# Performance work log

Measured on AMD Instinct MI355X. Metric: run time of the kernel, lower is better.

## Reference

```python
"""Hybrid decoder trunk: DEPTH post-norm (DeepNorm) layers, each = parallel gated token mixer + dense SwiGLU.

Token mixer (all branches read the same residual-stream input, ONE combined input projection,
per-branch D_MODEL-wide projections, per-channel sigmoid gates, ONE output projection):
  A: Griffin/Hawk recurrent branch: width-4 causal depthwise conv -> RG-LRU (associative scan), times GeLU gate branch
  B: sliding-window (128) grouped-query attention with learned per-head sinks, NoPE, banded blocks
  C: LongNet-style dilated causal attention, (window, dilation) = (128,1), (512,4), (2048,16), keys gathered by
     stride, outputs of the three patterns combined by their softmax denominators, NoPE
Channel mixer: dense SwiGLU FFN.
Input x: (BATCH, SEQ, D_MODEL) float32. Output: (BATCH, SEQ, D_MODEL).
"""
import math
import jax, jax.numpy as jnp
from jax import lax
import numpy as np

D_MODEL = 1024
BATCH = 16
SEQ = 2048
DEPTH = 4

HEAD_DIM = 64
N_BRANCHES = 3
LRU_W = D_MODEL
LRU_BLOCKS = D_MODEL // HEAD_DIM
LRU_BLOCK_W = LRU_W // LRU_BLOCKS
CONV_WIDTH = 4
LRU_C = 8.0
SWA_HEADS = D_MODEL // HEAD_DIM
SWA_KV_HEADS = SWA_HEADS // 4
SWA_GROUP = SWA_HEADS // SWA_KV_HEADS
SWA_WINDOW = 128
DIL_HEADS = D_MODEL // HEAD_DIM
DIL_CONFIGS = ((128, 1), (512, 4), (2048, 16))
FF_HIDDEN = int(math.ceil(8 * D_MODEL / 3 / 256) * 256)
DEEPNORM_ALPHA = (2.0 * DEPTH) ** 0.25
DEEPNORM_BETA = (8.0 * DEPTH) ** -0.25
LN_EPS = 1e-5
NEG_INF = -1e30
IN_WIDTHS = (LRU_W, LRU_W,
             SWA_HEADS * HEAD_DIM, SWA_KV_HEADS * HEAD_DIM, SWA_KV_HEADS * HEAD_DIM,
             DIL_HEADS * HEAD_DIM, DIL_HEADS * HEAD_DIM, DIL_HEADS * HEAD_DIM,
             N_BRANCHES * D_MODEL)
IN_WIDTH = sum(IN_WIDTHS)
BRANCH_W = D_MODEL


def layer_norm(x, g, b):
    xf = x.astype(jnp.float32)
    mu = jnp.mean(xf, axis=-1, keepdims=True)
    var = jnp.mean(jnp.square(xf - mu), axis=-1, keepdims=True)
    y = (xf - mu) * lax.rsqrt(var + LN_EPS)
    return (y * g.astype(jnp.float32) + b.astype(jnp.float32)).astype(x.dtype)


def banded_window_attention(q, k, v, window, sink=None):
    """Causal sliding-window attention over distances 0..window, in banded blocks of `window` queries.
    q: (B, L, Hk, G, Dh); k, v: (B, L, Hk, Dh); sink: optional (Hk*G,) logits.
    Returns o: (B, L, Hk, G, Dh) and log-sum-exp (B, L, Hk, G) (sink included in the denominator)."""
    bsz, L, hk, g, dh = q.shape
    blk = window
    nb = -(-L // blk)
    pad = nb * blk - L
    if pad:
        q = jnp.pad(q, ((0, 0), (0, pad), (0, 0), (0, 0), (0, 0)))
        k = jnp.pad(k, ((0, 0), (0, pad), (0, 0), (0, 0)))
        v = jnp.pad(v, ((0, 0), (0, pad), (0, 0), (0, 0)))
    qb = q.reshape(bsz, nb, blk, hk, g, dh)
    kb = k.reshape(bsz, nb, blk, hk, dh)
    vb = v.reshape(bsz, nb, blk, hk, dh)

    def with_prev(t):
        prev = jnp.pad(t[:, :-1], ((0, 0), (1, 0), (0, 0), (0, 0), (0, 0)))
        return jnp.concatenate([prev, t], axis=2)

    kk = with_prev(kb)
    vv = with_prev(vb)
    s = jnp.einsum('bnqhgd,bnkhd->bhgnqk', qb, kk,
                   preferred_element_type=jnp.float32) * (dh ** -0.5)
    qi = jnp.arange(blk)[:, None]
    kj = jnp.arange(2 * blk)[None, :]
    rel = qi + blk - kj
    key_exists = (jnp.arange(nb)[:, None, None] > 0) | (kj[None] >= blk)
    mask = (rel >= 0)[None] & (rel <= window)[None] & key_exists
    s = jnp.where(mask, s, NEG_INF)
    m = jnp.max(s, axis=-1)
    if sink is not None:
        sink_b = sink.astype(jnp.float32).reshape(hk, g, 1, 1)
        m = jnp.maximum(m, sink_b)
    p = jnp.exp(s - m[..., None])
    denom = jnp.sum(p, axis=-1)
    if sink is not None:
        denom = denom + jnp.exp(sink_b - m)
    o = jnp.einsum('bhgnqk,bnkhd->bnqhgd', p.astype(vv.dtype), vv,
                   preferred_element_type=jnp.float32)
    den_t = jnp.transpose(denom, (0, 3, 4, 1, 2))
    lse_t = jnp.transpose(m + jnp.log(denom), (0, 3, 4, 1, 2))
    o = (o / den_t[..., None]).reshape(bsz, nb * blk, hk, g, dh)[:, :L]
    lse = lse_t.reshape(bsz, nb * blk, hk, g)[:, :L]
    return o.astype(q.dtype), lse


def dilated_attention(q, k, v):
    """LongNet-style causal dilated attention. q, k, v: (B, S, H, Dh) -> (B, S, H, Dh).
    For (window, d): query t attends to t, t-d, t-2d, ..., t-window. Keys are gathered by stride d
    (positions with equal t mod d form a subsequence), giving a width window//d sliding window there."""
    bsz, S, H, dh = q.shape
    outs, lses = [], []
    for window, dil in DIL_CONFIGS:
        Ls = S // dil

        def to_sub(t):
            return t.reshape(bsz, Ls, dil, H, dh).transpose(0, 2, 1, 3, 4).reshape(bsz * dil, Ls, H, dh)

        o, lse = banded_window_attention(to_sub(q)[:, :, :, None], to_sub(k), to_sub(v), window // dil)
        o = o[:, :, :, 0].reshape(bsz, dil, Ls, H, dh).transpose(0, 2, 1, 3, 4).reshape(bsz, S, H, dh)
        lse = lse[:, :, :, 0].reshape(bsz, dil, Ls, H).transpose(0, 2, 1, 3).reshape(bsz, S, H)
        outs.append(o)
        lses.append(lse)
    w = jax.nn.softmax(jnp.stack(lses, axis=0), axis=0)
    o = jnp.sum(w[..., None] * jnp.stack(outs, axis=0).astype(jnp.float32), axis=0)
    return o.astype(q.dtype)


def rglru_branch(xr, gate_in, conv_w, conv_b, w_rg, b_rg, w_ig, b_ig, lru_lambda):
    """Griffin recurrent branch. xr, gate_in: (B, S, LRU_W) -> (B, S, LRU_W)."""
    bsz, S, W = xr.shape
    xp = jnp.pad(xr, ((0, 0), (CONV_WIDTH - 1, 0), (0, 0)))
    xc = sum(xp[:, j:j + S] * conv_w[j] for j in range(CONV_WIDTH)) + conv_b
    xh = xc.reshape(bsz, S, LRU_BLOCKS, LRU_BLOCK_W)
    r = jax.nn.sigmoid(jnp.einsum('bshi,hij->bshj', xh, w_rg).reshape(bsz, S, W) + b_rg)
    i = jax.nn.sigmoid(jnp.einsum('bshi,hij->bshj', xh, w_ig).reshape(bsz, S, W) + b_ig)
    log_a = -LRU_C * r.astype(jnp.float32) * jax.nn.softplus(-lru_lambda.astype(jnp.float32))
    a = jnp.exp(log_a)
    mult = jnp.sqrt(-jnp.expm1(2.0 * log_a))
    b = mult * (i * xc).astype(jnp.float32)

    def combine(e1, e2):
        a1, b1 = e1
        a2, b2 = e2
        return a1 * a2, a2 * b1 + b2

    _, h = lax.associative_scan(combine, (a, b), axis=1)
    return (h.astype(xr.dtype) * jax.nn.gelu(gate_in))


def hybrid_mixer(x, w_in, conv_w, conv_b, w_rg, b_rg, w_ig, b_ig, lru_lambda, sinks, w_branch, w_out):
    bsz, S, D = x.shape
    proj = x @ w_in
    split_at = list(np.cumsum(IN_WIDTHS)[:-1])
    lru_x, lru_gate, qb, kb, vb, qc, kc, vc, gates = jnp.split(proj, split_at, axis=-1)
    y_a = rglru_branch(lru_x, lru_gate, conv_w, conv_b, w_rg, b_rg, w_ig, b_ig, lru_lambda)
    o_b, _ = banded_window_attention(qb.reshape(bsz, S, SWA_KV_HEADS, SWA_GROUP, HEAD_DIM),
                                     kb.reshape(bsz, S, SWA_KV_HEADS, HEAD_DIM),
                                     vb.reshape(bsz, S, SWA_KV_HEADS, HEAD_DIM),
                                     SWA_WINDOW, sinks)
    y_b = o_b.reshape(bsz, S, SWA_HEADS * HEAD_DIM)
    y_c = dilated_attention(qc.reshape(bsz, S, DIL_HEADS, HEAD_DIM),
                            kc.reshape(bsz, S, DIL_HEADS, HEAD_DIM),
                            vc.reshape(bsz, S, DIL_HEADS, HEAD_DIM)).reshape(bsz, S, DIL_HEADS * HEAD_DIM)
    ys = jnp.stack([y_a, y_b, y_c], axis=2)
    branch = jnp.einsum('bsnc,ncd->bsnd', ys, w_branch)
    merged = jnp.sum(jax.nn.sigmoid(gates.reshape(bsz, S, N_BRANCHES, D)) * branch, axis=2)
    return merged @ w_out


def swiglu(x, w_ffn_in, w_ffn_out):
    h1, h3 = jnp.split(x @ w_ffn_in, 2, axis=-1)
    return (jax.nn.silu(h1) * h3) @ w_ffn_out


def setup_inputs(seed: int = 0) -> dict:
    key = jax.random.key(seed)
    ks = jax.random.split(key, 20)
    f32 = jnp.float32

    def nrm(k, shape, scale):
        return jax.random.normal(k, shape, f32) * scale

    u = jax.random.uniform(ks[7], (DEPTH, LRU_W), f32, 0.9, 0.999)
    return {
        "x": jax.random.normal(ks[0], (BATCH, SEQ, D_MODEL), f32),
        "w_in": nrm(ks[1], (DEPTH, D_MODEL, IN_WIDTH), D_MODEL ** -0.5),
        "conv_w": nrm(ks[2], (DEPTH, CONV_WIDTH, LRU_W), CONV_WIDTH ** -0.5),
        "conv_b": nrm(ks[3], (DEPTH, LRU_W), 0.02),
        "w_rg": nrm(ks[4], (DEPTH, LRU_BLOCKS, LRU_BLOCK_W, LRU_BLOCK_W), LRU_BLOCK_W ** -0.5),
        "b_rg": nrm(ks[5], (DEPTH, LRU_W), 0.02),
        "w_ig": nrm(ks[6], (DEPTH, LRU_BLOCKS, LRU_BLOCK_W, LRU_BLOCK_W), LRU_BLOCK_W ** -0.5),
        "b_ig": nrm(ks[8], (DEPTH, LRU_W), 0.02),
        "lru_lambda": jnp.log(u / (1.0 - u)),
        "sinks": nrm(ks[9], (DEPTH, SWA_HEADS), 0.5),
        "w_branch": nrm(ks[10], (DEPTH, N_BRANCHES, BRANCH_W, D_MODEL), DEEPNORM_BETA * BRANCH_W ** -0.5),
        "w_out": nrm(ks[11], (DEPTH, D_MODEL, D_MODEL), DEEPNORM_BETA * D_MODEL ** -0.5),
        "ln1_g": 1.0 + nrm(ks[12], (DEPTH, D_MODEL), 0.02),
        "ln1_b": nrm(ks[13], (DEPTH, D_MODEL), 0.02),
        "w_ffn_in": nrm(ks[14], (DEPTH, D_MODEL, 2 * FF_HIDDEN), DEEPNORM_BETA * D_MODEL ** -0.5),
        "w_ffn_out": nrm(ks[15], (DEPTH, FF_HIDDEN, D_MODEL), DEEPNORM_BETA * FF_HIDDEN ** -0.5),
        "ln2_g": 1.0 + nrm(ks[16], (DEPTH, D_MODEL), 0.02),
        "ln2_b": nrm(ks[17], (DEPTH, D_MODEL), 0.02),
    }


def reference(x, w_in, conv_w, conv_b, w_rg, b_rg, w_ig, b_ig, lru_lambda, sinks, w_branch, w_out,
              ln1_g, ln1_b, w_ffn_in, w_ffn_out, ln2_g, ln2_b):
    for l in range(DEPTH):
        mix = hybrid_mixer(x, w_in[l], conv_w[l], conv_b[l], w_rg[l], b_rg[l], w_ig[l], b_ig[l],
                           lru_lambda[l], sinks[l], w_branch[l], w_out[l])
        x = layer_norm(DEEPNORM_ALPHA * x + mix, ln1_g[l], ln1_b[l])
        ffn = swiglu(x, w_ffn_in[l], w_ffn_out[l])
        x = layer_norm(DEEPNORM_ALPHA * x + ffn, ln2_g[l], ln2_b[l])
    return x
```

## Files before the change

kernel.hip:

```cpp
#include <hip/hip_runtime.h>
#include <hip/hip_cooperative_groups.h>
#include <cstdio>
namespace cg = cooperative_groups;

#ifndef MK_MULTI
#define MK_MULTI 0
#endif

#ifndef PROBE_ST
#define PROBE_ST -1
#define PROBE_REP 0
#endif
#ifndef PH_MASK
#define PH_MASK 255
#endif
#define LAS __attribute__((address_space(3)))
typedef unsigned short bf16_t;
typedef short bf16x8 __attribute__((ext_vector_type(8)));
typedef short s16x4 __attribute__((ext_vector_type(4)));
typedef float f32x4 __attribute__((ext_vector_type(4)));
typedef float f32x16 __attribute__((ext_vector_type(16)));
typedef unsigned u32x4 __attribute__((ext_vector_type(4)));
typedef unsigned u32x2 __attribute__((ext_vector_type(2)));

// ... 183 lines not shown
            PG8_LDB(B0, 1, 0); PG8_LDB(B1, 1, 1); PG8_SCHED; PG8_LDA(At, 1, 0); PG8_STAGE(PG8_SA(0, 1), a2 + hstepA, voffA);
            PG8_WAIT_V(8); PG8_WAIT_L(0); PG8_BAR; PG8_MMA(0, 0, At, B0); PG8_MMA(0, 1, At, B1); PG8_BAR; PG8_SCHED;
            PG8_LDA(At, 1, 1); PG8_STAGE(PG8_SB(1, 0), b3, voffB); PG8_STAGE(PG8_SB(1, 1), b3 + hstepB, voffB); PG8_STAGE(PG8_SA(1, 0), a3, voffA);
            PG8_WAIT_V(8); PG8_WAIT_L(0); PG8_BAR; PG8_MMA(1, 0, At, B0); PG8_MMA(1, 1, At, B1); PG8_BAR; PG8_SCHED;
        }
        if (wr == 0) PG8_BAR;
        const bool keep = E(acc, cur, wr, wc, fr, fq);
        if (!has_next) break;
        if (!keep) {
#pragma unroll
            for (int a = 0; a < 2; ++a)
#pragma unroll
                for (int b = 0; b < 2; ++b)
#pragma unroll
                    for (int m = 0; m < 4; ++m)
#pragma unroll
                        for (int n = 0; n < 2; ++n) acc[a][b][m][n] = (f32x4){0.f, 0.f, 0.f, 0.f};
        }
        cur = nxt; cA = nA; cB = nB; ++ui;
        if (wr == 1) PG8_BAR;
    }
    PG8_WAIT_V(0);
    PG8_BAR;
#undef PG8_SA
#undef PG8_SB
#undef PG8_STAGE
#undef PG8_LDA
#undef PG8_LDB
#undef PG8_MMA
#undef PG8_WAIT_V
#undef PG8_WAIT_L
#undef PG8_BAR
#undef PG8_SCHED
}
}

struct Args { const float* in[18]; float* out; unsigned char* ws; int ph_lo, ph_hi; };
enum { I_X = 0, I_WIN, I_CONVW, I_CONVB, I_WRG, I_BRG, I_WIG, I_BIG, I_LAM, I_SINK, I_WBR, I_WOUT, I_LN1G, I_LN1B, I_WF1, I_WF2, I_LN2G, I_LN2B };

template <int MODE>
__device__ __forceinline__ void transpose_item(const float* W, int K, int N, bf16_t* WT, int row_off, LAS float* scr, int item, int lane) {
    const int nblk = N / 32, kb = item / nblk, nb = item % nblk, k0 = 64 * kb, n0 = 32 * nb;
#pragma unroll 8
    for (int i = 0; i < 32; ++i) { const int kk = 2 * i + (lane >> 5); scr[kk * 33 + (lane & 31)] = W[(size_t)(k0 + kk) * N + n0 + (lane & 31)]; }
    LDS_WAIT();
    const int c = lane & 7;
#pragma unroll
    for (int j = 0; j < 4; ++j) { const int n = (lane >> 3) + 8 * j; const LAS float* s = scr + (8 * c) * 33 + n;
        u32x4 o; o.x = pk2(s[0 * 33], s[1 * 33]); o.y = pk2(s[2 * 33], s[3 * 33]); o.z = pk2(s[4 * 33], s[5 * 33]); o.w = pk2(s[6 * 33], s[7 * 33]);
        int row = n0 + n;
        if (MODE == 1) { const int sgl = row >= FFH ? 1 : 0; const int jj = row - sgl * FFH; row = 8 * (jj >> 2) + 4 * sgl + (jj & 3); }
        *(u32x4*)(WT + (size_t)(row_off + row) * K + k0 + 8 * c) = o; }
    LDS_WAIT();
}
__device__ __forceinline__ void phase_weights(const Args& a, int l, unsigned char* ws, LAS unsigned char* lds, int gw, int NGW, int wave, int lane) {
    LAS float* scr = (LAS float*)(lds + wave * 16384);
    constexpr int I_IN = 16 * (INW / 32), I_BR1 = 16 * 32, I_OUT = 16 * 32, I_F1 = 16 * (FF2 / 32), I_F2 = (FFH / 64) * 32;
    constexpr int NIT = I_IN + 3 * I_BR1 + I_OUT + I_F1 + I_F2;
    for (int it = gw; it < NIT; it += NGW) {
        int r = it;
        if (r < I_IN) { transpose_item<0>(a.in[I_WIN] + (size_t)l * DM * INW, DM, INW, (bf16_t*)(ws + WS_WIN), 0, scr, r, lane); continue; } r -= I_IN;
        if (r < 3 * I_BR1) { const int n = r / I_BR1; transpose_item<0>(a.in[I_WBR] + ((size_t)l * 3 + n) * DM * DM, DM, DM, (bf16_t*)(ws + WS_WBR), n * DM, scr, r - n * I_BR1, lane); continue; } r -= 3 * I_BR1;
        if (r < I_OUT) { transpose_item<0>(a.in[I_WOUT] + (size_t)l * DM * DM, DM, DM, (bf16_t*)(ws + WS_WOUT), 0, scr, r, lane); continue; } r -= I_OUT;
        if (r < I_F1) { transpose_item<1>(a.in[I_WF1] + (size_t)l * DM * FF2, DM, FF2, (bf16_t*)(ws + WS_WF1), 0, scr, r, lane); continue; } r -= I_F1;
        transpose_item<0>(a.in[I_WF2] + (size_t)l * FFH * DM, FFH, DM, (bf16_t*)(ws + WS_WF2), 0, scr, r, lane);
    }
}

__device__ __forceinline__ void phase_ln(const float* zx, float* xo, bf16_t* xb, const float* g, const float* b, int nrows, int gw, int NGW, int lane) {
    f32x4 gv[4], bv[4];
#pragma unroll
    for (int j = 0; j < 4; ++j) { gv[j] = *((const f32x4*)g + lane + 64 * j); bv[j] = *((const f32x4*)b + lane + 64 * j); }
    for (int m = gw; m < nrows; m += NGW) {
        const f32x4* xr = (const f32x4*)(zx + (size_t)m * DM) + lane; f32x4* xw = (f32x4*)(xo + (size_t)m * DM) + lane;
        f32x4 v[4]; float s = 0.f;
#pragma unroll
        for (int j = 0; j < 4; ++j) { v[j] = xr[64 * j]; s += (v[j].x + v[j].y) + (v[j].z + v[j].w); }
        const float mean = wave_sum(s) * (1.f / DM); float s2 = 0.f;
#pragma unroll
        for (int j = 0; j < 4; ++j) { v[j] = v[j] - mean; s2 += (v[j].x * v[j].x + v[j].y * v[j].y) + (v[j].z * v[j].z + v[j].w * v[j].w); }
        const float rstd = 1.f / sqrtf(wave_sum(s2) * (1.f / DM) + LN_EPS);
        u32x2* o8 = (u32x2*)(xb + (size_t)m * DM) + lane;
#pragma unroll
        for (int j = 0; j < 4; ++j) { const f32x4 y = v[j] * rstd * gv[j] + bv[j]; xw[64 * j] = y; u32x2 w; w.x = pk2(y.x, y.y); w.y = pk2(y.z, y.w); o8[64 * j] = w; }
    }
}
__device__ __forceinline__ void phase_init(const float* x, bf16_t* xb, int gw, int NGW, int lane) {
    for (int m = gw; m < MTOT; m += NGW) {
        const f32x4* xr = (const f32x4*)(x + (size_t)m * DM) + lane; u32x2* o8 = (u32x2*)(xb + (size_t)m * DM) + lane;
#pragma unroll
        for (int j = 0; j < 4; ++j) { const f32x4 y = xr[64 * j]; u32x2 w; w.x = pk2(y.x, y.y); w.y = pk2(y.z, y.w); o8[64 * j] = w; }
    }
}

constexpr int LRU_A_OFF = 0, LRU_A_PITCH = 144, LRU_XF_OFF = 18432, LRU_XF_PITCH = 33, LRU_AGG_OFF = 18432 + 128 * 33 * 4  , LRU_CARRY_OFF = LRU_AGG_OFF + 8 * 32 * 8;
__device__ __forceinline__ void lru_item(const Args& a, int l, int item, LAS unsigned char* lds, const bf16_t* P, bf16_t* Ya, int tid, int wave, int lane) {
    const int bl = item >> 5, hb = (item >> 1) & 15, half = item & 1;
    const int row0 = bl * SEQ, chb = 64 * hb, cho = chb + 32 * half;
    LAS unsigned char* Abuf = lds + LRU_A_OFF; LAS float* xcf = (LAS float*)(lds + LRU_XF_OFF); LAS float* wagg = (LAS float*)(lds + LRU_AGG_OFF); LAS float* carry = (LAS float*)(lds + LRU_CARRY_OFF);
    const int fr = lane & 15, q = lane >> 4;
    bf16x8 bw[4][2];
#pragma unroll
    for (int nt = 0; nt < 4; ++nt) { const float* wsrc = (nt < 2 ? a.in[I_WRG] : a.in[I_WIG]) + ((size_t)(l * 16 + hb) * 64) * 64 + 32 * half + 16 * (nt & 1) + fr;
#pragma unroll
        for (int ks = 0; ks < 2; ++ks) { unsigned w[4];
#pragma unroll
            for (int j = 0; j < 4; ++j) { const int k = 32 * ks + 8 * q + 2 * j; w[j] = pk2(wsrc[(size_t)k * 64], wsrc[(size_t)(k + 1) * 64]); }
            bw[nt][ks] = __builtin_bit_cast(bf16x8, (u32x4){w[0], w[1], w[2], w[3]}); } }
    float brg[2], big[2], sp[2];
#pragma unroll
    for (int cc = 0; cc < 2; ++cc) { const int ch = cho + 16 * cc + fr; brg[cc] = a.in[I_BRG][l * DM + ch]; big[cc] = a.in[I_BIG][l * DM + ch];
        sp[cc] = 8.0f * log1pf(expf(-a.in[I_LAM][l * DM + ch])); }
    const int cp = tid & 31, tg = tid >> 5; const int cch = chb + 2 * cp;
    float cw[4][2], cb[2];
#pragma unroll
    for (int j = 0; j < 4; ++j) { cw[j][0] = a.in[I_CONVW][(l * 4 + j) * DM + cch]; cw[j][1] = a.in[I_CONVW][(l * 4 + j) * DM + cch + 1]; }
    cb[0] = a.in[I_CONVB][l * DM + cch]; cb[1] = a.in[I_CONVB][l * DM + cch + 1];
    if (tid < 64) carry[tid] = 0.f;
    for (int tile = 0; tile < SEQ / 128; ++tile) {
        const int t0 = tile * 128, par = tile & 1;
        {
            float xv[11][2];
#pragma unroll
            for (int j = 0; j < 11; ++j) { const int t = t0 + 8 * tg - 3 + j; unsigned w = 0u; if (t >= 0) w = *(const unsigned*)(P + (size_t)(row0 + t) * INW + C_LX + cch); xv[j][0] = bf_lo(w); xv[j][1] = bf_hi(w); }
#pragma unroll
            for (int i = 0; i < 8; ++i) { float x0 = cb[0], x1 = cb[1];
#pragma unroll
                for (int j = 0; j < 4; ++j) { x0 += cw[j][0] * xv[i + j][0]; x1 += cw[j][1] * xv[i + j][1]; }
                const int tt = 8 * tg + i;
                *(LAS unsigned*)(Abuf + tt * LRU_A_PITCH + 4 * cp) = pk2(x0, x1);
                if ((cp >> 4) == half) { xcf[tt * LRU_XF_PITCH + 2 * (cp & 15)] = x0; xcf[tt * LRU_XF_PITCH + 2 * (cp & 15) + 1] = x1; } }
        }
        LDS_WAIT(); __syncthreads();
        f32x4 acc[4];
#pragma unroll
        for (int nt = 0; nt < 4; ++nt) acc[nt] = (f32x4){0.f, 0.f, 0.f, 0.f};
#pragma unroll
        for (int ks = 0; ks < 2; ++ks) { const bf16x8 af = *(const LAS bf16x8*)(Abuf + (16 * wave + fr) * LRU_A_PITCH + 64 * ks + 16 * q);
#pragma unroll
            for (int nt = 0; nt < 4; ++nt) acc[nt] = __builtin_amdgcn_mfma_f32_16x16x32_bf16(af, bw[nt][ks], acc[nt], 0, 0, 0); }
        bf16_t gt[2][4];
#pragma unroll
        for (int cc = 0; cc < 2; ++cc)
#pragma unroll
            for (int i = 0; i < 4; ++i) gt[cc][i] = P[(size_t)(row0 + t0 + 16 * wave + 4 * q + i) * INW + C_LG + cho + 16 * cc + fr];
        float A_[2][4], H_[2][4], Ae[2], He[2];
#pragma unroll
        for (int cc = 0; cc < 2; ++cc) {
            float av[4], bv[4];
#pragma unroll
            for (int i = 0; i < 4; ++i) { const int tt = 16 * wave + 4 * q + i;
                const float r = sigm(acc[cc][i] + brg[cc]), ig = sigm(acc[cc + 2][i] + big[cc]);
                const float la = -r * sp[cc];
                av[i] = expf(la); const float mult = sqrtf(-expm1f(2.0f * la));
                bv[i] = mult * ig * xcf[tt * LRU_XF_PITCH + 16 * cc + fr]; }
            H_[cc][0] = bv[0]; A_[cc][0] = av[0];
#pragma unroll
            for (int i = 1; i < 4; ++i) { H_[cc][i] = av[i] * H_[cc][i - 1] + bv[i]; A_[cc][i] = av[i] * A_[cc][i - 1]; }
            float Ag = A_[cc][3], Hg = H_[cc][3];
            float t = __shfl_up(Ag, 16), u = __shfl_up(Hg, 16); if (q >= 1) { Hg = Ag * u + Hg; Ag = Ag * t; }
            t = __shfl_up(Ag, 32); u = __shfl_up(Hg, 32); if (q >= 2) { Hg = Ag * u + Hg; Ag = Ag * t; }
            t = __shfl_up(Ag, 16); u = __shfl_up(Hg, 16); Ae[cc] = q ? t : 1.0f; He[cc] = q ? u : 0.0f;
            if (q == 3) { wagg[(wave * 32 + 16 * cc + fr) * 2] = Ag; wagg[(wave * 32 + 16 * cc + fr) * 2 + 1] = Hg; }
        }
        LDS_WAIT(); __syncthreads();
#pragma unroll
        for (int cc = 0; cc < 2; ++cc) { const int c = 16 * cc + fr;
            float hin = carry[par * 32 + c];
            for (int w2 = 0; w2 < wave; ++w2) hin = wagg[(w2 * 32 + c) * 2] * hin + wagg[(w2 * 32 + c) * 2 + 1];
            const float hl = Ae[cc] * hin + He[cc];
#pragma unroll
            for (int i = 0; i < 4; ++i) { const float hv = A_[cc][i] * hl + H_[cc][i];
                if (i == 3 && wave == 7 && q == 3) carry[(par ^ 1) * 32 + c] = hv;
                const float gx = bf2f(gt[cc][i]); const float uu = 0.7978845608028654f * (gx + 0.044715f * gx * gx * gx);
                const float yv = hv * gx * sigm(2.0f * uu);
                Ya[(size_t)(row0 + t0 + 16 * wave + 4 * q + i) * DM + cho + c] = (bf16_t)f2bf(yv); } }
    }
    LDS_WAIT(); __syncthreads();
}

__device__ __forceinline__ void attn_item(const bf16_t* __restrict__ P, bf16_t* __restrict__ Y, int row0, int qcol, int kcol, int vcol, int ycol, int tq,
                                          int a0, int nA, int r4, int nB, float sink2, bool has_sink, LAS unsigned char* vb, int lane) {
    const int r = lane & 31, h = lane >> 5;
    constexpr float CS = 0.125f * LOG2E;
    bf16x8 qf[4];
    { const bf16_t* qp = P + (size_t)(row0 + tq) * INW + qcol + 8 * h;
#pragma unroll
      for (int ks = 0; ks < 4; ++ks) qf[ks] = *(const bf16x8*)(qp + 16 * ks); }
    f32x16 o0, o1;
#pragma unroll
    for (int i = 0; i < 16; ++i) { o0[i] = 0.f; o1[i] = 0.f; }
    float m = -1e30f, lsum = 0.f;
    const int nT = nA + nB;
    bf16x8 kf[4], vr[4];
    const int vrow = lane >> 3, vc = lane & 7;
#define ATT_PARAMS(ti, kt0, kst) do { if ((ti) < nA) { kt0 = a0 + 32 * (ti); kst = 1; } else { kt0 = r4 + 128 * ((ti) - nA); kst = 4; } } while (0)
#define ATT_LOAD(ti) do { int kt0_, kst_; ATT_PARAMS(ti, kt0_, kst_); \
        const bf16_t* kp_ = P + (size_t)(row0 + kt0_ + kst_ * r) * INW + kcol + 8 * h; \
        _Pragma("unroll") for (int ks = 0; ks < 4; ++ks) kf[ks] = *(const bf16x8*)(kp_ + 16 * ks); \
        _Pragma("unroll") for (int i = 0; i < 4; ++i) vr[i] = *(const bf16x8*)(P + (size_t)(row0 + kt0_ + kst_ * (8 * i + vrow)) * INW + vcol + 8 * vc); } while (0)
    ATT_LOAD(0);
    const int vwoff = (vc >> 2) * 2048 + vrow * 64 + (vc & 3) * 16;
    const int g = lane >> 4, idx = lane & 15;
    const int vroff = (4 * h + (idx >> 2)) * 64 + 32 * (g & 1) + 8 * (idx & 3);
    for (int ti = 0; ti < nT; ++ti) {
        int kt0, kst; ATT_PARAMS(ti, kt0, kst);
        const bool mode1 = ti >= nA;
        asm volatile("" ::: "memory");
#pragma unroll
        for (int i = 0; i < 4; ++i) *(LAS bf16x8*)(vb + vwoff + i * 512) = vr[i];
        bf16x8 kc[4];
#pragma unroll
        for (int ks = 0; ks < 4; ++ks) kc[ks] = kf[ks];
        if (ti + 1 < nT) ATT_LOAD(ti + 1);
        f32x16 s;
#pragma unroll
        for (int i = 0; i < 16; ++i) s[i] = 0.f;
#pragma unroll
        for (int ks = 0; ks < 4; ++ks) s = __builtin_amdgcn_mfma_f32_32x32x16_bf16(kc[ks], qf[ks], s, 0, 0, 0);
        float mx = -1e30f;
#pragma unroll
        for (int i = 0; i < 16; ++i) { const int n = (i & 3) + 8 * (i >> 2) + 4 * h; const int dlt = tq - (kt0 + kst * n);
            float lw;
            if (!mode1) lw = (dlt >= 0 && dlt <= 128) ? 0.f : -__builtin_inff();
            else { const int w = (dlt >= 0) ? ((dlt <= 512 ? 1 : 0) + ((dlt & 15) == 0 ? 1 : 0)) : 0; lw = (w == 0) ? -__builtin_inff() : (w == 2 ? 1.0f : 0.f); }
            s[i] = s[i] * CS + lw; mx = fmaxf(mx, s[i]); }
        mx = fmaxf(mx, __shfl_xor(mx, 32));
        const float mn = fmaxf(m, mx); const float alpha = ex2(m - mn); m = mn;
        float rs = 0.f;
#pragma unroll
        for (int i = 0; i < 16; ++i) { s[i] = ex2(s[i] - mn); rs += s[i]; }
        lsum = lsum * alpha + rs;
#pragma unroll
        for (int i = 0; i < 16; ++i) { o0[i] *= alpha; o1[i] *= alpha; }
        bf16x8 pf[2];
#pragma unroll
        for (int sb = 0; sb < 2; ++sb) { u32x4 w; w.x = pk2(s[8 * sb + 0], s[8 * sb + 1]); w.y = pk2(s[8 * sb + 2], s[8 * sb + 3]); w.z = pk2(s[8 * sb + 4], s[8 * sb + 5]); w.w = pk2(s[8 * sb + 6], s[8 * sb + 7]);
            pf[sb] = __builtin_bit_cast(bf16x8, w); }
        LDS_WAIT();
#pragma unroll
        for (int dt = 0; dt < 2; ++dt)
#pragma unroll
            for (int sb = 0; sb < 2; ++sb) {
                const s16x4 v0 = __builtin_bit_cast(s16x4, __builtin_amdgcn_ds_read_tr16_b64_v4i16((LAS s16x4*)(vb + vroff + dt * 2048 + sb * 1024)));
                const s16x4 v1 = __builtin_bit_cast(s16x4, __builtin_amdgcn_ds_read_tr16_b64_v4i16((LAS s16x4*)(vb + vroff + dt * 2048 + sb * 1024 + 512)));
                const bf16x8 vf = (bf16x8){v0[0], v0[1], v0[2], v0[3], v1[0], v1[1], v1[2], v1[3]};
                if (dt == 0) o0 = __builtin_amdgcn_mfma_f32_32x32x16_bf16(vf, pf[sb], o0, 0, 0, 0);
                else o1 = __builtin_amdgcn_mfma_f32_32x32x16_bf16(vf, pf[sb], o1, 0, 0, 0);
            }
        asm volatile("" ::: "memory");
    }
#undef ATT_LOAD
#undef ATT_PARAMS
    lsum += __shfl_xor(lsum, 32);
    float scale;
    if (has_sink) { const float mf = fmaxf(m, sink2); const float al = ex2(m - mf); scale = al * rcpf_(lsum * al + ex2(sink2 - mf)); }
    else scale = rcpf_(lsum);
    bf16_t* yp = Y + (size_t)(row0 + tq) * DM + ycol + 4 * h;
#pragma unroll
    for (int g4 = 0; g4 < 4; ++g4) {
        u32x2 w0; w0.x = pk2(o0[4 * g4] * scale, o0[4 * g4 + 1] * scale); w0.y = pk2(o0[4 * g4 + 2] * scale, o0[4 * g4 + 3] * scale); *(u32x2*)(yp + 8 * g4) = w0;
        u32x2 w1; w1.x = pk2(o1[4 * g4] * scale, o1[4 * g4 + 1] * scale); w1.y = pk2(o1[4 * g4 + 2] * scale, o1[4 * g4 + 3] * scale); *(u32x2*)(yp + 32 + 8 * g4) = w1;
    }
}

__device__ __forceinline__ void phase_mixer(const Args& a, int l, LAS unsigned char* lds, const bf16_t* P, bf16_t* Yb, int tid, int wave, int lane) {
    for (int item = blockIdx.x; item < SEQ_PER_CH * 32; item += gridDim.x) lru_item(a, l, item, lds, P, Yb, tid, wave, lane);
    LAS unsigned char* vb = lds + wave * 4096;
    const int W = blockIdx.x * 8 + wave, NW = gridDim.x * 8;
    for (int it = W; it < SEQ_PER_CH * 16 * 64; it += NW) {
        const int bl = it >> 10, hq = (it >> 6) & 15, blk = it & 63; const int t0 = 32 * blk;
        const int a0 = t0 >= 128 ? t0 - 128 : 0, nA = (t0 + 32 - a0) >> 5;
        attn_item(P, Yb + (size_t)MC * DM, bl * SEQ, C_QB + 64 * hq, C_KB + 64 * (hq >> 2), C_VB + 64 * (hq >> 2), 64 * hq, t0 + (lane & 31), a0, nA, 0, 0,
                  a.in[I_SINK][l * 16 + hq] * LOG2E, true, vb, lane);
    }
    for (int wk = W; wk < SEQ_PER_CH * 16 * 16; wk += NW) {
        const int bl = wk >> 8, hq = (wk >> 4) & 15, pg = wk & 15, r4 = pg & 3, aa = pg >> 2;
#pragma unroll 1
        for (int k = 0; k < 4; ++k) {
            const int blk = (k == 0) ? aa : (k == 1) ? 7 - aa : (k == 2) ? 8 + aa : 15 - aa; const int T0 = 128 * blk;
            const int a0 = T0 >= 128 ? T0 - 128 : 0, nA = (T0 + 128 - a0) >> 5, nB = blk + 1;
            attn_item(P, Yb + (size_t)2 * MC * DM, bl * SEQ, C_QC + 64 * hq, C_KC + 64 * hq, C_VC + 64 * hq, 64 * hq, T0 + r4 + 4 * (lane & 31), a0, nA, r4, nB, 0.f, false, vb, lane);
        }
    }
}


#define XB_TMO      128
#define XB_XCNT(j)  (256  + 64 * (j))
#define XB_XSUB(j)  (1280 + 64 * (j))
#define XB_XGEN(j)  (2304 + 64 * (j))
#define XB_TOP      3328
#define XB_TOPGEN   3392
#define XCD_BAR_WORDS 3456
#define XB_SPIN_CAP (1u << 18)
__device__ __forceinline__ unsigned xb_ld(unsigned* p)              { return __hip_atomic_load(p, __ATOMIC_RELAXED, __HIP_MEMORY_SCOPE_AGENT); }
__device__ __forceinline__ unsigned xb_add(unsigned* p, unsigned v) { return __hip_atomic_fetch_add(p, v, __ATOMIC_RELAXED, __HIP_MEMORY_SCOPE_AGENT); }
__device__ __forceinline__ unsigned xb_xcc_id() { return (unsigned)__builtin_amdgcn_s_getreg((3 << 11) | 20) & 0xFu; }
#define XB_SPIN(cond, bar) do { unsigned _sp = 0; while (cond) { __builtin_amdgcn_s_sleep(1); \
    if ((++_sp & 255u) == 0u) { if (xb_ld(&(bar)[XB_TMO])) break; if (_sp > XB_SPIN_CAP) { atomicAdd(&(bar)[XB_TMO], 1u); break; } } } } while (0)
struct XcdBarrier { unsigned* bar; unsigned x; volatile LAS unsigned* st; };
__device__ __forceinline__ XcdBarrier xcd_barrier_post(unsigned* bar, volatile LAS unsigned* st) {
    XcdBarrier b; b.bar = bar; b.x = xb_xcc_id(); b.st = st;
    if (threadIdx.x == 0) (void)xb_add(&bar[XB_XCNT(b.x)], 1u);
    return b;
}
__device__ __forceinline__ void xcd_barrier_complete(unsigned* bar, unsigned x, unsigned& nloc, unsigned& nx) {
    const unsigned G = gridDim.x * gridDim.y * gridDim.z;
    unsigned sum, cnt, mine, sp = 0u;
    for (;;) {
        sum = 0u; cnt = 0u; mine = 0u;
#pragma unroll
        for (unsigned j = 0; j < 16; ++j) { const unsigned c = xb_ld(&bar[XB_XCNT(j)]); sum += c; cnt += (c > 0u) ? 1u : 0u; mine = (j == x) ? c : mine; }
        if (sum == G) break;
        __builtin_amdgcn_s_sleep(1);
        if ((++sp & 255u) == 0u) { if (xb_ld(&bar[XB_TMO])) break; if (sp > XB_SPIN_CAP) { atomicAdd(&bar[XB_TMO], 1u); break; } }
    }
    nloc = mine > 0u ? mine : 1u; nx = cnt > 0u ? cnt : 1u;
}
__device__ __forceinline__ void xcd_barrier(const XcdBarrier& b) {
    asm volatile("s_waitcnt vmcnt(0)" ::: "memory");
    __syncthreads();
    if (threadIdx.x == 0) {
        unsigned* bar = b.bar;
        __builtin_amdgcn_s_waitcnt(0);
        unsigned nloc = b.st[0], nx = b.st[1];
        if (nloc == 0u) { xcd_barrier_complete(bar, b.x, nloc, nx); b.st[0] = nloc; b.st[1] = nx; }
        const unsigned old = xb_add(&bar[XB_XSUB(b.x)], 1u);
        const unsigned gen = old / nloc;
        if (old + 1u == (gen + 1u) * nloc) {
            __builtin_amdgcn_fence(__ATOMIC_RELEASE, "agent");
            asm volatile("s_waitcnt vmcnt(0)" ::: "memory");
            const unsigned og = xb_add(&bar[XB_TOP], 1u);
            const unsigned tg = og / nx;
            if (og + 1u == (tg + 1u) * nx) xb_add(&bar[XB_TOPGEN], 1u);
            else XB_SPIN(xb_ld(&bar[XB_TOPGEN]) == tg, bar);
            __builtin_amdgcn_fence(__ATOMIC_ACQUIRE, "agent");
            xb_add(&bar[XB_XGEN(b.x)], 1u);
            asm volatile("s_waitcnt vmcnt(0)" ::: "memory");
        } else {
            XB_SPIN(xb_ld(&bar[XB_XGEN(b.x)]) == gen, bar);
            __builtin_amdgcn_fence(__ATOMIC_ACQUIRE, "agent");
            asm volatile("s_waitcnt vmcnt(0)" ::: "memory");
        }
    }
    __syncthreads();
}

__global__ void __launch_bounds__(512, 2) mega_fwd(Args a) {
    extern __shared__ __attribute__((aligned(16))) unsigned char lds_raw[];
    LAS unsigned char* lds = (LAS unsigned char*)lds_raw;
    const int tid = threadIdx.x, lane = tid & 63, wave = __builtin_amdgcn_readfirstlane(tid >> 6);
    const int G = gridDim.x, gw = blockIdx.x * 8 + wave, NGW = G * 8;
    unsigned char* ws = a.ws;
    bf16_t* XB = (bf16_t*)(ws + WS_XB); bf16_t* PROJ = (bf16_t*)(ws + WS_PROJ); bf16_t* YB = (bf16_t*)(ws + WS_Y); bf16_t* MRG = (bf16_t*)(ws + WS_MRG); bf16_t* HB = (bf16_t*)(ws + WS_H);
    cg::grid_group grid = cg::this_grid();
    volatile LAS unsigned* MISC = (volatile LAS unsigned*)(lds + 131072);
    if (tid < 64) MISC[tid] = 0u;
    __syncthreads();
    unsigned* barw = (unsigned*)(ws + WS_CTL);
    XcdBarrier bar; bar.bar = barw; bar.x = 0; bar.st = MISC + 8;
    const bool multi_phase = (a.ph_hi - a.ph_lo) > 1;
    if (multi_phase) {
        for (int i = blockIdx.x * 512 + tid; i < XCD_BAR_WORDS; i += G * 512) barw[i] = 0u;
        grid.sync();
        bar = xcd_barrier_post(barw, MISC + 8);
    }
    const int tid0 = tid, lane0 = lane;
#pragma unroll 1
    for (int ph = a.ph_lo; ph < a.ph_hi; ++ph) {
        if (ph > a.ph_lo) { if (PROBE_ST == 11) grid.sync(); else xcd_barrier(bar); if (PROBE_ST == 9) { for (int r9 = 0; r9 < PROBE_REP; ++r9) xcd_barrier(bar); } }
        int tid = tid0, lane = lane0; asm volatile("" : "+v"(tid), "+v"(lane));
        if (ph == 0) { phase_init(a.in[I_X], XB, gw, NGW, lane); continue; }
        const int qq = ph - 1, l = qq / 17, rr = qq % 17;
        if (rr == 0) { for (int r8 = 0; r8 <= (PROBE_ST == 8 ? PROBE_REP : 0); ++r8) phase_weights(a, l, ws, lds, gw, NGW, wave, lane); if (PROBE_ST == 10) phase_weights(a, (l + 2) & 3, ws + WS_END, lds, gw, NGW, wave, lane); continue; }
        const int c = (rr - 1) >> 3, st = (rr - 1) & 7;
        const size_t crow = (size_t)c * MC;
        float* xres = a.out + crow * DM; bf16_t* xb = XB + crow * DM;
        const int nrep = (st == PROBE_ST) ? PROBE_REP : 0;
#pragma unroll 1
        for (int rep = 0; rep <= nrep; ++rep) {
        float* xdst = (rep < nrep) ? (float*)(ws + WS_END) : xres;
        if (rep) __syncthreads();
        int tid = tid0, lane = lane0; asm volatile("" : "+v"(tid), "+v"(lane));
        if (st == 0 && (PH_MASK & 1)) {
            pg8::StaticOrder S; S.init(MC, INW, G, (int)blockIdx.x); pg8::EpiProj E{PROJ, INW};
            pg8::gemm_phase(lds, xb, DM, (const bf16_t*)(ws + WS_WIN), DM, S, E, tid);
        } else if (st == 1 && (PH_MASK & 2)) {
            phase_mixer(a, l, lds, PROJ, YB, tid, wave, lane);
        } else if (st == 2 && (PH_MASK & 4)) {
            pg8::BranchOrder S; S.init(G, (int)blockIdx.x); pg8::EpiBranch E{PROJ, MRG};
            pg8::gemm_phase(lds, YB, DM, (const bf16_t*)(ws + WS_WBR), DM, S, E, tid);
        } else if (st == 3 && (PH_MASK & 8)) {
            pg8::StaticOrder S; S.init(MC, DM, G, (int)blockIdx.x); pg8::EpiResid E{(l == 0 ? a.in[I_X] : a.out) + crow * DM, xdst};
            pg8::gemm_phase(lds, MRG, DM, (const bf16_t*)(ws + WS_WOUT), DM, S, E, tid);
        } else if (st == 4 && (PH_MASK & 16)) {
            phase_ln(xres, xdst, xb, a.in[I_LN1G] + l * DM, a.in[I_LN1B] + l * DM, MC, gw, NGW, lane);
        } else if (st == 5 && (PH_MASK & 32)) {
            pg8::StaticOrder S; S.init(MC, FF2, G, (int)blockIdx.x); pg8::EpiSwiGLU E{HB};
            pg8::gemm_phase(lds, xb, DM, (const bf16_t*)(ws + WS_WF1), DM, S, E, tid);
        } else if (st == 6 && (PH_MASK & 64)) {
            pg8::StaticOrder S; S.init(MC, DM, G, (int)blockIdx.x); pg8::EpiResid E{xres, xdst};
            pg8::gemm_phase(lds, HB, FFH, (const bf16_t*)(ws + WS_WF2), FFH, S, E, tid);
        } else if (PH_MASK & 128) {
            phase_ln(xres, xdst, xb, a.in[I_LN2G] + l * DM, a.in[I_LN2B] + l * DM, MC, gw, NGW, lane);
        }
        }
    }
}

extern "C" void kernel_launch(void* const* d_in, const int* in_sizes, int n_in, void* d_out, int out_size, void* d_ws, size_t ws_size, hipStream_t stream) {
    static int grid = 0;
    if (grid == 0) {
        if (n_in != 18 || out_size != MTOT * DM || ws_size < WS_NEED) { fprintf(stderr, "kernel_launch: unexpected shapes (n_in %d out %d ws %zu)\n", n_in, out_size, ws_size); grid = -1; return; }
        int dev = 0, cus = 0, per_cu = 0;
        hipGetDevice(&dev); hipDeviceGetAttribute(&cus, hipDeviceAttributeMultiprocessorCount, dev);
        if (hipFuncSetAttribute((const void*)mega_fwd, hipFuncAttributeMaxDynamicSharedMemorySize, LDS_BYTES) != hipSuccess) { fprintf(stderr, "kernel_launch: hipFuncSetAttribute failed\n"); grid = -1; return; }
        if (hipOccupancyMaxActiveBlocksPerMultiprocessor(&per_cu, (const void*)mega_fwd, 512, LDS_BYTES) != hipSuccess || per_cu < 1) { fprintf(stderr, "kernel_launch: occupancy query says %d\n", per_cu); per_cu = 1; }
        (void)hipGetLastError();
        grid = cus * per_cu;
    }
    if (grid < 0) return;
    Args a{};
    for (int i = 0; i < 18; ++i) a.in[i] = (const float*)d_in[i];
    a.out = (float*)d_out; a.ws = (unsigned char*)d_ws;
#if MK_MULTI
    for (int ph = 0; ph < NPH; ++ph) { a.ph_lo = ph; a.ph_hi = ph + 1; hipLaunchKernelGGL(mega_fwd, dim3(grid), dim3(512), LDS_BYTES, stream, a); }
#else
    a.ph_lo = 0; a.ph_hi = NPH;
    void* args[] = {&a};
    hipError_t e = hipLaunchCooperativeKernel((const void*)mega_fwd, dim3(grid), dim3(512), args, LDS_BYTES, stream);
    if (e != hipSuccess) fprintf(stderr, "cooperative launch failed: %s (grid %d)\n", hipGetErrorString(e), grid);
#endif
}
```

Measured before the change: 9.494 ms.

## Specialize attention tile masking by tile class and skip redundant rescaling

Factors the attention tile body into a template specialized by mask mode. Fully-visible band tiles skip masking, and dilated tiles use precomputed per-lane bonus and far-penalty vectors instead of per-element integer tests. The output rescale is skipped when no lane's running max changed. The change also simplifies the RG-LRU coefficient math (exp2 plus hardware sqrt of 1-a^2 in place of expm1f), reworks address arithmetic to unsigned byte offsets, and adds probe hooks. Risks are subtle mask-classification errors and small accuracy differences in the LRU multiplier.

Result: faster. 9.266 ms (-2.4%).

```diff
diff --git a/kernel.hip b/kernel.hip
--- a/kernel.hip
+++ b/kernel.hip
@@ -359,7 +359,7 @@
             for (int i = 0; i < 4; ++i) { const int tt = 16 * wave + 4 * q + i;
                 const float r = sigm(acc[cc][i] + brg[cc]), ig = sigm(acc[cc + 2][i] + big[cc]);
                 const float la = -r * sp[cc];
-                av[i] = expf(la); const float mult = sqrtf(-expm1f(2.0f * la));
+                av[i] = ex2(la * LOG2E); const float mult = __builtin_amdgcn_sqrtf(1.0f - av[i] * av[i]);
                 bv[i] = mult * ig * xcf[tt * LRU_XF_PITCH + 16 * cc + fr]; }
             H_[cc][0] = bv[0]; A_[cc][0] = av[0];
 #pragma unroll
@@ -386,10 +386,57 @@
     LDS_WAIT(); __syncthreads();
 }
 
-__device__ __forceinline__ void attn_item(const bf16_t* __restrict__ P, bf16_t* __restrict__ Y, int row0, int qcol, int kcol, int vcol, int ycol, int tq,
+enum { M_BAND = 0, M_NONE = 1, M_BGEN = 2, M_BNEAR = 3, M_BFAR = 4 };
+template <int MODE>
+__device__ __forceinline__ void attn_tile(f32x16& o0, f32x16& o1, float& m, float& lsum, const bf16x8 (&kc)[4], const bf16x8 (&qf)[4], const int dbase,
+                                          const float (&bonus)[4], const float (&farv)[4], LAS unsigned char* vb, const int vroff) {
+    constexpr float CS = 0.125f * LOG2E;
+    const float NINF = -__builtin_inff();
+    f32x16 s;
+#pragma unroll
+    for (int i = 0; i < 16; ++i) s[i] = 0.f;
+#pragma unroll
+    for (int ks = 0; ks < 4; ++ks) s = __builtin_amdgcn_mfma_f32_32x32x16_bf16(kc[ks], qf[ks], s, 0, 0, 0);
+    float mx = -1e30f;
+#pragma unroll
+    for (int i = 0; i < 16; ++i) { const int ci = (i & 3) + 8 * (i >> 2);
+        if (MODE == M_NONE) s[i] = s[i] * CS;
+        else { float lw;
+            if (MODE == M_BAND) { const int dlt = dbase - ci; lw = ((unsigned)dlt <= 128u) ? 0.f : NINF; }
+            else if (MODE == M_BGEN) { const int dlt = dbase - 4 * ci; lw = ((unsigned)dlt <= 512u) ? bonus[i & 3] : (dlt >= 0 ? farv[i & 3] : NINF); }
+            else if (MODE == M_BNEAR) lw = bonus[i & 3];
+            else lw = farv[i & 3];
+            s[i] = s[i] * CS + lw; }
+        mx = fmaxf(mx, s[i]); }
+    mx = fmaxf(mx, __shfl_xor(mx, 32));
+    const float mn = fmaxf(m, mx); const float alpha = ex2(m - mn);
+    float rs = 0.f;
+#pragma unroll
+    for (int i = 0; i < 16; ++i) { s[i] = ex2(s[i] - mn); rs += s[i]; }
+    lsum = lsum * alpha + rs;
+    if (__builtin_amdgcn_ballot_w64(mn > m) != 0ull) {
+#pragma unroll
+        for (int i = 0; i < 16; ++i) { o0[i] *= alpha; o1[i] *= alpha; } }
+    m = mn;
+    bf16x8 pf[2];
+#pragma unroll
+    for (int sb = 0; sb < 2; ++sb) { u32x4 w; w.x = pk2(s[8 * sb + 0], s[8 * sb + 1]); w.y = pk2(s[8 * sb + 2], s[8 * sb + 3]); w.z = pk2(s[8 * sb + 4], s[8 * sb + 5]); w.w = pk2(s[8 * sb + 6], s[8 * sb + 7]);
+        pf[sb] = __builtin_bit_cast(bf16x8, w); }
+    LDS_WAIT();
+#pragma unroll
+    for (int dt = 0; dt < 2; ++dt)
+#pragma unroll
+        for (int sb = 0; sb < 2; ++sb) {
+            const s16x4 v0 = __builtin_bit_cast(s16x4, __builtin_amdgcn_ds_read_tr16_b64_v4i16((LAS s16x4*)(vb + vroff + dt * 2048 + sb * 1024)));
+            const s16x4 v1 = __builtin_bit_cast(s16x4, __builtin_amdgcn_ds_read_tr16_b64_v4i16((LAS s16x4*)(vb + vroff + dt * 2048 + sb * 1024 + 512)));
+            const bf16x8 vf = (bf16x8){v0[0], v0[1], v0[2], v0[3], v1[0], v1[1], v1[2], v1[3]};
+            if (dt == 0) o0 = __builtin_amdgcn_mfma_f32_32x32x16_bf16(vf, pf[sb], o0, 0, 0, 0);
+            else o1 = __builtin_amdgcn_mfma_f32_32x32x16_bf16(vf, pf[sb], o1, 0, 0, 0);
+        }
+}
+__device__ __forceinline__ void attn_item(const bf16_t* __restrict__ P, bf16_t* __restrict__ Y, int row0, int qcol, int kcol, int vcol, int ycol, int tq, int tq0,
                                           int a0, int nA, int r4, int nB, float sink2, bool has_sink, LAS unsigned char* vb, int lane) {
     const int r = lane & 31, h = lane >> 5;
-    constexpr float CS = 0.125f * LOG2E;
     bf16x8 qf[4];
     { const bf16_t* qp = P + (size_t)(row0 + tq) * INW + qcol + 8 * h;
 #pragma unroll
@@ -398,21 +445,26 @@
 #pragma unroll
     for (int i = 0; i < 16; ++i) { o0[i] = 0.f; o1[i] = 0.f; }
     float m = -1e30f, lsum = 0.f;
-    const int nT = nA + nB;
+    float bonus[4], farv[4];
+#pragma unroll
+    for (int k = 0; k < 4; ++k) { bonus[k] = (k == (lane & 3)) ? 1.0f : 0.0f; farv[k] = (k == (lane & 3)) ? 0.0f : -__builtin_inff(); }
+    const int nT = nA + nB, blk = nB - 1;
     bf16x8 kf[4], vr[4];
     const int vrow = lane >> 3, vc = lane & 7;
-#define ATT_PARAMS(ti, kt0, kst) do { if ((ti) < nA) { kt0 = a0 + 32 * (ti); kst = 1; } else { kt0 = r4 + 128 * ((ti) - nA); kst = 4; } } while (0)
-#define ATT_LOAD(ti) do { int kt0_, kst_; ATT_PARAMS(ti, kt0_, kst_); \
-        const bf16_t* kp_ = P + (size_t)(row0 + kt0_ + kst_ * r) * INW + kcol + 8 * h; \
-        _Pragma("unroll") for (int ks = 0; ks < 4; ++ks) kf[ks] = *(const bf16x8*)(kp_ + 16 * ks); \
-        _Pragma("unroll") for (int i = 0; i < 4; ++i) vr[i] = *(const bf16x8*)(P + (size_t)(row0 + kt0_ + kst_ * (8 * i + vrow)) * INW + vcol + 8 * vc); } while (0)
+    const unsigned lk1 = (unsigned)((r * INW + kcol + 8 * h) * 2), lk4 = (unsigned)((4 * r * INW + kcol + 8 * h) * 2);
+    const unsigned lv1 = (unsigned)((vrow * INW + vcol + 8 * vc) * 2), lv4 = (unsigned)((4 * vrow * INW + vcol + 8 * vc) * 2);
+#define ATT_LOAD(ti) do { const bool sb_ = (ti) >= nA; const int kt0_ = sb_ ? r4 + 128 * ((ti) - nA) : a0 + 32 * (ti); \
+        const char* pb_ = (const char*)P + (size_t)(unsigned)(row0 + kt0_) * (unsigned)(INW * 2); \
+        const unsigned lk_ = sb_ ? lk4 : lk1, lv_ = sb_ ? lv4 : lv1, vs_ = sb_ ? (unsigned)(32 * INW * 2) : (unsigned)(8 * INW * 2); \
+        _Pragma("unroll") for (int ks = 0; ks < 4; ++ks) kf[ks] = *(const bf16x8*)(pb_ + lk_ + 32 * ks); \
+        _Pragma("unroll") for (int i = 0; i < 4; ++i) vr[i] = *(const bf16x8*)(pb_ + lv_ + i * vs_); } while (0)
     ATT_LOAD(0);
     const int vwoff = (vc >> 2) * 2048 + vrow * 64 + (vc & 3) * 16;
     const int g = lane >> 4, idx = lane & 15;
     const int vroff = (4 * h + (idx >> 2)) * 64 + 32 * (g & 1) + 8 * (idx & 3);
     for (int ti = 0; ti < nT; ++ti) {
-        int kt0, kst; ATT_PARAMS(ti, kt0, kst);
-        const bool mode1 = ti >= nA;
+        const bool sweepB = ti >= nA;
+        const int kt0 = sweepB ? r4 + 128 * (ti - nA) : a0 + 32 * ti;
         asm volatile("" ::: "memory");
 #pragma unroll
         for (int i = 0; i < 4; ++i) *(LAS bf16x8*)(vb + vwoff + i * 512) = vr[i];
@@ -420,45 +472,21 @@
 #pragma unroll
         for (int ks = 0; ks < 4; ++ks) kc[ks] = kf[ks];
         if (ti + 1 < nT) ATT_LOAD(ti + 1);
-        f32x16 s;
-#pragma unroll
-        for (int i = 0; i < 16; ++i) s[i] = 0.f;
-#pragma unroll
-        for (int ks = 0; ks < 4; ++ks) s = __builtin_amdgcn_mfma_f32_32x32x16_bf16(kc[ks], qf[ks], s, 0, 0, 0);
-        float mx = -1e30f;
-#pragma unroll
-        for (int i = 0; i < 16; ++i) { const int n = (i & 3) + 8 * (i >> 2) + 4 * h; const int dlt = tq - (kt0 + kst * n);
-            float lw;
-            if (!mode1) lw = (dlt >= 0 && dlt <= 128) ? 0.f : -__builtin_inff();
-            else { const int w = (dlt >= 0) ? ((dlt <= 512 ? 1 : 0) + ((dlt & 15) == 0 ? 1 : 0)) : 0; lw = (w == 0) ? -__builtin_inff() : (w == 2 ? 1.0f : 0.f); }
-            s[i] = s[i] * CS + lw; mx = fmaxf(mx, s[i]); }
-        mx = fmaxf(mx, __shfl_xor(mx, 32));
-        const float mn = fmaxf(m, mx); const float alpha = ex2(m - mn); m = mn;
-        float rs = 0.f;
-#pragma unroll
-        for (int i = 0; i < 16; ++i) { s[i] = ex2(s[i] - mn); rs += s[i]; }
-        lsum = lsum * alpha + rs;
-#pragma unroll
-        for (int i = 0; i < 16; ++i) { o0[i] *= alpha; o1[i] *= alpha; }
-        bf16x8 pf[2];
-#pragma unroll
-        for (int sb = 0; sb < 2; ++sb) { u32x4 w; w.x = pk2(s[8 * sb + 0], s[8 * sb + 1]); w.y = pk2(s[8 * sb + 2], s[8 * sb + 3]); w.z = pk2(s[8 * sb + 4], s[8 * sb + 5]); w.w = pk2(s[8 * sb + 6], s[8 * sb + 7]);
-            pf[sb] = __builtin_bit_cast(bf16x8, w); }
-        LDS_WAIT();
-#pragma unroll
-        for (int dt = 0; dt < 2; ++dt)
-#pragma unroll
-            for (int sb = 0; sb < 2; ++sb) {
-                const s16x4 v0 = __builtin_bit_cast(s16x4, __builtin_amdgcn_ds_read_tr16_b64_v4i16((LAS s16x4*)(vb + vroff + dt * 2048 + sb * 1024)));
-                const s16x4 v1 = __builtin_bit_cast(s16x4, __builtin_amdgcn_ds_read_tr16_b64_v4i16((LAS s16x4*)(vb + vroff + dt * 2048 + sb * 1024 + 512)));
-                const bf16x8 vf = (bf16x8){v0[0], v0[1], v0[2], v0[3], v1[0], v1[1], v1[2], v1[3]};
-                if (dt == 0) o0 = __builtin_amdgcn_mfma_f32_32x32x16_bf16(vf, pf[sb], o0, 0, 0, 0);
-                else o1 = __builtin_amdgcn_mfma_f32_32x32x16_bf16(vf, pf[sb], o1, 0, 0, 0);
-            }
+        if (!sweepB) {
+            const int du = tq0 - kt0;
+            const int dbase = tq - kt0 - 4 * h;
+            if (has_sink && (du == 32 || du == 64 || du == 96)) attn_tile<M_NONE>(o0, o1, m, lsum, kc, qf, dbase, bonus, farv, vb, vroff);
+            else attn_tile<M_BAND>(o0, o1, m, lsum, kc, qf, dbase, bonus, farv, vb, vroff);
+        } else {
+            const int d = blk - (ti - nA);
+            const int dbase = tq - kt0 - 16 * h;
+            if (d >= 5) attn_tile<M_BFAR>(o0, o1, m, lsum, kc, qf, dbase, bonus, farv, vb, vroff);
+            else if (d >= 1 && d <= 3) attn_tile<M_BNEAR>(o0, o1, m, lsum, kc, qf, dbase, bonus, farv, vb, vroff);
+            else attn_tile<M_BGEN>(o0, o1, m, lsum, kc, qf, dbase, bonus, farv, vb, vroff);
+        }
         asm volatile("" ::: "memory");
     }
 #undef ATT_LOAD
-#undef ATT_PARAMS
     lsum += __shfl_xor(lsum, 32);
     float scale;
     if (has_sink) { const float mf = fmaxf(m, sink2); const float al = ex2(m - mf); scale = al * rcpf_(lsum * al + ex2(sink2 - mf)); }
@@ -471,23 +499,23 @@
     }
 }
 
-__device__ __forceinline__ void phase_mixer(const Args& a, int l, LAS unsigned char* lds, const bf16_t* P, bf16_t* Yb, int tid, int wave, int lane) {
-    for (int item = blockIdx.x; item < SEQ_PER_CH * 32; item += gridDim.x) lru_item(a, l, item, lds, P, Yb, tid, wave, lane);
+__device__ __forceinline__ void phase_mixer(const Args& a, int l, LAS unsigned char* lds, const bf16_t* P, bf16_t* Yb, int tid, int wave, int lane, int parts) {
+    if (parts & 1) for (int item = blockIdx.x; item < SEQ_PER_CH * 32; item += gridDim.x) lru_item(a, l, item, lds, P, Yb, tid, wave, lane);
     LAS unsigned char* vb = lds + wave * 4096;
     const int W = blockIdx.x * 8 + wave, NW = gridDim.x * 8;
-    for (int it = W; it < SEQ_PER_CH * 16 * 64; it += NW) {
+    if (parts & 2) for (int it = W; it < SEQ_PER_CH * 16 * 64; it += NW) {
         const int bl = it >> 10, hq = (it >> 6) & 15, blk = it & 63; const int t0 = 32 * blk;
         const int a0 = t0 >= 128 ? t0 - 128 : 0, nA = (t0 + 32 - a0) >> 5;
-        attn_item(P, Yb + (size_t)MC * DM, bl * SEQ, C_QB + 64 * hq, C_KB + 64 * (hq >> 2), C_VB + 64 * (hq >> 2), 64 * hq, t0 + (lane & 31), a0, nA, 0, 0,
+        attn_item(P, Yb + (size_t)MC * DM, bl * SEQ, C_QB + 64 * hq, C_KB + 64 * (hq >> 2), C_VB + 64 * (hq >> 2), 64 * hq, t0 + (lane & 31), t0, a0, nA, 0, 0,
                   a.in[I_SINK][l * 16 + hq] * LOG2E, true, vb, lane);
     }
-    for (int wk = W; wk < SEQ_PER_CH * 16 * 16; wk += NW) {
+    if (parts & 4) for (int wk = W; wk < SEQ_PER_CH * 16 * 16; wk += NW) {
         const int bl = wk >> 8, hq = (wk >> 4) & 15, pg = wk & 15, r4 = pg & 3, aa = pg >> 2;
 #pragma unroll 1
         for (int k = 0; k < 4; ++k) {
             const int blk = (k == 0) ? aa : (k == 1) ? 7 - aa : (k == 2) ? 8 + aa : 15 - aa; const int T0 = 128 * blk;
             const int a0 = T0 >= 128 ? T0 - 128 : 0, nA = (T0 + 128 - a0) >> 5, nB = blk + 1;
-            attn_item(P, Yb + (size_t)2 * MC * DM, bl * SEQ, C_QC + 64 * hq, C_KC + 64 * hq, C_VC + 64 * hq, 64 * hq, T0 + r4 + 4 * (lane & 31), a0, nA, r4, nB, 0.f, false, vb, lane);
+            attn_item(P, Yb + (size_t)2 * MC * DM, bl * SEQ, C_QC + 64 * hq, C_KC + 64 * hq, C_VC + 64 * hq, 64 * hq, T0 + r4 + 4 * (lane & 31), T0 + r4, a0, nA, r4, nB, 0.f, false, vb, lane);
         }
     }
 }
@@ -584,17 +612,18 @@
         const int c = (rr - 1) >> 3, st = (rr - 1) & 7;
         const size_t crow = (size_t)c * MC;
         float* xres = a.out + crow * DM; bf16_t* xb = XB + crow * DM;
-        const int nrep = (st == PROBE_ST) ? PROBE_REP : 0;
+        const int nrep = (st == PROBE_ST || st + 20 == PROBE_ST) ? PROBE_REP : 0;
 #pragma unroll 1
         for (int rep = 0; rep <= nrep; ++rep) {
         float* xdst = (rep < nrep) ? (float*)(ws + WS_END) : xres;
-        if (rep) __syncthreads();
+        if (rep) { if (PROBE_ST >= 20) xcd_barrier(bar); else __syncthreads(); }
         int tid = tid0, lane = lane0; asm volatile("" : "+v"(tid), "+v"(lane));
         if (st == 0 && (PH_MASK & 1)) {
             pg8::StaticOrder S; S.init(MC, INW, G, (int)blockIdx.x); pg8::EpiProj E{PROJ, INW};
             pg8::gemm_phase(lds, xb, DM, (const bf16_t*)(ws + WS_WIN), DM, S, E, tid);
         } else if (st == 1 && (PH_MASK & 2)) {
-            phase_mixer(a, l, lds, PROJ, YB, tid, wave, lane);
+            phase_mixer(a, l, lds, PROJ, YB, tid, wave, lane, 7);
+            if (PROBE_ST >= 30 && PROBE_ST <= 32) { __syncthreads(); phase_mixer(a, l, lds, PROJ, YB, tid, wave, lane, 1 << (PROBE_ST - 30)); }
         } else if (st == 2 && (PH_MASK & 4)) {
             pg8::BranchOrder S; S.init(G, (int)blockIdx.x); pg8::EpiBranch E{PROJ, MRG};
             pg8::gemm_phase(lds, YB, DM, (const bf16_t*)(ws + WS_WBR), DM, S, E, tid);
```
